# Optimization experiments

Hardware: AMD Instinct MI355X
Metric: run time of the kernel (lower is better)

Reference implementation:

```python
import numpy as np
import jax
import jax.numpy as jnp
from jax import lax

D_MODEL = 1024
BATCH = 4
SEQ = 8192
DEPTH = 1

HEAD_DIM = 64
NSA_HEADS = 8
NSA_KV_HEADS = 2
NSA_GROUP = NSA_HEADS // NSA_KV_HEADS
MOBA_HEADS = 8
D_NSA = NSA_HEADS * HEAD_DIM
D_NSA_KV = NSA_KV_HEADS * HEAD_DIM
D_MOBA = MOBA_HEADS * HEAD_DIM
D_MIX = D_NSA + D_MOBA
N_NSA_BRANCHES = 3
ROPE_THETA = 500000.0
ROPE_DIM = HEAD_DIM // 4
CMP_BLOCK = 32
CMP_STRIDE = 16
CMP_HIDDEN = 4 * HEAD_DIM
SEL_BLOCK = 64
SEL_TOPK = 16
WINDOW = 512
NSA_Q_CHUNK = 64
MOBA_BLOCK = 256
MOBA_TOPK = 3
MOBA_Q_CHUNK = 32
LN_EPS = 1e-5
DEEPNORM_ALPHA = (2.0 * DEPTH) ** 0.25
DEEPNORM_BETA = (8.0 * DEPTH) ** -0.25
NEG_BIG = -1e30
POS_BIG = 1e30

PROJ_SIZES = (D_NSA, D_NSA_KV, D_NSA_KV, D_NSA_KV, D_NSA_KV, D_NSA_KV, D_NSA_KV,
              N_NSA_BRANCHES * NSA_HEADS, D_NSA, D_MOBA, D_MOBA, D_MOBA, D_MOBA)
VALUE_SLOTS = (2, 4, 6, 11)
D_PROJ = sum(PROJ_SIZES)
PROJ_OFFSETS = tuple(int(o) for o in np.cumsum(PROJ_SIZES)[:-1])


def rope_tables(T):
    inv_freq = ROPE_THETA ** (-jnp.arange(0, ROPE_DIM, 2, dtype=jnp.float32) / ROPE_DIM)
    ang = jnp.arange(T, dtype=jnp.float32)[:, None] * inv_freq[None, :]
    return jnp.cos(ang), jnp.sin(ang)


def partial_rope(x, cos, sin):
    half = ROPE_DIM // 2
    xr = x[..., :ROPE_DIM].astype(jnp.float32)
    x1, x2 = xr[..., :half], xr[..., half:]
    c = cos[None, :, None, :]
    s = sin[None, :, None, :]
    rot = jnp.concatenate([x1 * c - x2 * s, x2 * c + x1 * s], axis=-1).astype(x.dtype)
    return jnp.concatenate([rot, x[..., ROPE_DIM:]], axis=-1)


def masked_softmax(s, mask):
    s = jnp.where(mask, s.astype(jnp.float32), NEG_BIG)
    m = jnp.max(s, axis=-1, keepdims=True)
    e = jnp.where(mask, jnp.exp(s - m), 0.0)
    d = jnp.sum(e, axis=-1, keepdims=True)
    return e / jnp.where(d > 0, d, 1.0)


def layer_norm(h, gain, bias):
    hf = h.astype(jnp.float32)
    mu = jnp.mean(hf, axis=-1, keepdims=True)
    var = jnp.mean(jnp.square(hf - mu), axis=-1, keepdims=True)
    y = (hf - mu) * lax.rsqrt(var + LN_EPS) * gain.astype(jnp.float32) + bias.astype(jnp.float32)
    return y.astype(h.dtype)


def gather_blocks(blocks, idx):
    return jax.vmap(jax.vmap(lambda bl, ix: bl[ix]))(blocks, idx)


def compress(kv, pos, w1, b1, w2):
    B, T, G, d = kv.shape
    n_per = CMP_BLOCK // CMP_STRIDE
    nc0 = T // CMP_STRIDE
    nc = nc0 - n_per + 1
    ch = kv.reshape(B, nc0, CMP_STRIDE, G, d)
    blocks = jnp.concatenate([ch[:, i:i + nc] for i in range(n_per)], axis=2)
    blocks = blocks + pos[None, None, :, None, :]
    flat = blocks.transpose(0, 3, 1, 2, 4).reshape(B, G, nc, CMP_BLOCK * d)
    return jax.nn.silu(flat @ w1 + b1) @ w2


def nsa_attention(q, k_cmp, v_cmp, k_slc, v_slc, k_win, v_win, gate_logits,
                  cmp_pos_k, cmp_w1_k, cmp_b1_k, cmp_w2_k,
                  cmp_pos_v, cmp_w1_v, cmp_b1_v, cmp_w2_v, cos, sin):
    B, T = q.shape[0], q.shape[1]
    G, R, d = NSA_KV_HEADS, NSA_GROUP, HEAD_DIM
    scale = d ** -0.5

    def to_groups(a):
        return a.reshape(B, T, G, R, d).transpose(0, 2, 3, 1, 4)

    q_raw = to_groups(q)
    q_rot = to_groups(partial_rope(q, cos, sin))

    kc = compress(k_cmp, cmp_pos_k, cmp_w1_k, cmp_b1_k, cmp_w2_k)
    vc = compress(v_cmp, cmp_pos_v, cmp_w1_v, cmp_b1_v, cmp_w2_v)
    nc = kc.shape[2]
    ns = T // SEL_BLOCK
    ks = partial_rope(k_slc, cos, sin).transpose(0, 2, 1, 3).reshape(B, G, ns, SEL_BLOCK, d)
    vs = v_slc.transpose(0, 2, 1, 3).reshape(B, G, ns, SEL_BLOCK, d)
    pad = ((0, 0), (0, 0), (WINDOW, 0), (0, 0))
    kw = jnp.pad(partial_rope(k_win, cos, sin).transpose(0, 2, 1, 3), pad)
    vw = jnp.pad(v_win.transpose(0, 2, 1, 3), pad)
    gates = jax.nn.sigmoid(gate_logits.astype(jnp.float32)).reshape(B, T, G, R, N_NSA_BRANCHES)
    gates = gates.transpose(0, 2, 3, 1, 4)

    c_start = jnp.arange(nc)[:, None] * CMP_STRIDE
    s_start = jnp.arange(ns)[None, :] * SEL_BLOCK
    overlap = ((c_start < s_start + SEL_BLOCK) & (c_start + CMP_BLOCK > s_start)).astype(jnp.float32)
    cmp_end = jnp.arange(nc) * CMP_STRIDE + CMP_BLOCK - 1
    n_sel = min(SEL_TOPK, ns)
    Qc = NSA_Q_CHUNK
    blk_ids = jnp.arange(ns)

    def chunk(c):
        s0 = c * Qc
        t = s0 + jnp.arange(Qc)
        qr = lax.dynamic_slice_in_dim(q_rot, s0, Qc, axis=3)
        qn = lax.dynamic_slice_in_dim(q_raw, s0, Qc, axis=3)
        g = lax.dynamic_slice_in_dim(gates, s0, Qc, axis=3)

        sc = jnp.einsum('bghqd,bgcd->bghqc', qn, kc) * scale
        pc = masked_softmax(sc, cmp_end[None, :] <= t[:, None])
        o_cmp = jnp.einsum('bghqc,bgcd->bghqd', pc.astype(vc.dtype), vc)

        imp = jnp.einsum('bghqc,cs->bgqs', pc, overlap)
        qblk = (t // SEL_BLOCK)[:, None]
        forced = (blk_ids[None, :] == 0) | (blk_ids[None, :] == qblk) | (blk_ids[None, :] == qblk - 1)
        imp = jnp.where(forced, POS_BIG, jnp.where(blk_ids[None, :] > qblk, NEG_BIG, imp))
        _, idx = lax.top_k(imp, n_sel)
        gk = gather_blocks(ks, idx)
        gv = gather_blocks(vs, idx)
        kpos = idx[..., None] * SEL_BLOCK + jnp.arange(SEL_BLOCK)
        ms = (kpos <= t[None, None, :, None, None]).reshape(B, G, 1, Qc, n_sel * SEL_BLOCK)
        ss = jnp.einsum('bghqd,bgqnld->bghqnl', qr, gk) * scale
        ps = masked_softmax(ss.reshape(B, G, R, Qc, n_sel * SEL_BLOCK), ms)
        ps = ps.reshape(ss.shape).astype(gv.dtype)
        o_slc = jnp.einsum('bghqnl,bgqnld->bghqd', ps, gv)

        kwin = lax.dynamic_slice_in_dim(kw, s0, Qc + WINDOW, axis=2)
        vwin = lax.dynamic_slice_in_dim(vw, s0, Qc + WINDOW, axis=2)
        kpos_w = (s0 - WINDOW + jnp.arange(Qc + WINDOW))[None, :]
        mw = (kpos_w <= t[:, None]) & (kpos_w > t[:, None] - WINDOW) & (kpos_w >= 0)
        sw = jnp.einsum('bghqd,bgkd->bghqk', qr, kwin) * scale
        pw = masked_softmax(sw, mw).astype(vwin.dtype)
        o_win = jnp.einsum('bghqk,bgkd->bghqd', pw, vwin)

        o = g[..., 0:1] * o_cmp + g[..., 1:2] * o_slc + g[..., 2:3] * o_win
        return o.astype(q.dtype)

    out = lax.map(chunk, jnp.arange(T // Qc))
    return out.transpose(1, 0, 4, 2, 3, 5).reshape(B, T, D_NSA)


def moba_attention(q, k, v, cos, sin):
    B, T = q.shape[0], q.shape[1]
    H, d, MB = MOBA_HEADS, HEAD_DIM, MOBA_BLOCK
    scale = d ** -0.5
    nb = max(-(-T // MB), 2)
    Tp = nb * MB
    pad = ((0, 0), (0, Tp - T), (0, 0), (0, 0))
    qp = jnp.pad(partial_rope(q, cos, sin), pad).transpose(0, 2, 1, 3)
    kp = jnp.pad(partial_rope(k, cos, sin), pad).transpose(0, 2, 1, 3)
    vp = jnp.pad(v, pad).transpose(0, 2, 1, 3)
    kb = kp.reshape(B, H, nb, MB, d)
    vb = vp.reshape(B, H, nb, MB, d)
    kmean = jnp.mean(kb.astype(jnp.float32), axis=3)
    k_top = min(MOBA_TOPK, nb - 1)
    Qc = MOBA_Q_CHUNK
    blk_ids = jnp.arange(nb)

    def chunk(c):
        s0 = c * Qc
        own = s0 // MB
        t = s0 + jnp.arange(Qc)
        qc = lax.dynamic_slice_in_dim(qp, s0, Qc, axis=2)
        sg = jnp.einsum('bhqd,bhnd->bhqn', qc.astype(jnp.float32), kmean)
        sg = jnp.where(blk_ids < own, sg, NEG_BIG)
        _, idx = lax.top_k(sg, k_top)
        valid = idx < own
        gk = gather_blocks(kb, idx)
        gv = gather_blocks(vb, idx)
        sp = jnp.einsum('bhqd,bhqnld->bhqnl', qc, gk).reshape(B, H, Qc, k_top * MB)
        mp = jnp.broadcast_to(valid[..., None], (B, H, Qc, k_top, MB)).reshape(B, H, Qc, k_top * MB)
        ko = lax.dynamic_slice_in_dim(kp, own * MB, MB, axis=2)
        vo = lax.dynamic_slice_in_dim(vp, own * MB, MB, axis=2)
        so = jnp.einsum('bhqd,bhld->bhql', qc, ko)
        mo = jnp.broadcast_to((own * MB + jnp.arange(MB))[None, :] <= t[:, None], so.shape)
        s = jnp.concatenate([sp, so], axis=-1) * scale
        m = jnp.concatenate([mp, mo], axis=-1)
        p = masked_softmax(s, m).astype(v.dtype)
        pp = p[..., :k_top * MB].reshape(B, H, Qc, k_top, MB)
        o = jnp.einsum('bhqnl,bhqnld->bhqd', pp, gv) + jnp.einsum('bhql,bhld->bhqd', p[..., k_top * MB:], vo)
        return o.astype(q.dtype)

    out = lax.map(chunk, jnp.arange(Tp // Qc))
    return out.transpose(1, 0, 3, 2, 4).reshape(B, Tp, D_MOBA)[:, :T]


def hybrid_layer(x, w_in, cmp_pos_k, cmp_w1_k, cmp_b1_k, cmp_w2_k,
                 cmp_pos_v, cmp_w1_v, cmp_b1_v, cmp_w2_v, w_out, ln_gain, ln_bias, cos, sin):
    B, T, _ = x.shape
    proj = x @ w_in
    (nsa_q, nsa_kc, nsa_vc, nsa_ks, nsa_vs, nsa_kw, nsa_vw, nsa_g, nsa_z,
     moba_q, moba_k, moba_v, moba_z) = jnp.split(proj, list(PROJ_OFFSETS), axis=-1)

    def heads(a, h):
        return a.reshape(B, T, h, HEAD_DIM)

    y_nsa = nsa_attention(heads(nsa_q, NSA_HEADS),
                          heads(nsa_kc, NSA_KV_HEADS), heads(nsa_vc, NSA_KV_HEADS),
                          heads(nsa_ks, NSA_KV_HEADS), heads(nsa_vs, NSA_KV_HEADS),
                          heads(nsa_kw, NSA_KV_HEADS), heads(nsa_vw, NSA_KV_HEADS),
                          nsa_g, cmp_pos_k, cmp_w1_k, cmp_b1_k, cmp_w2_k,
                          cmp_pos_v, cmp_w1_v, cmp_b1_v, cmp_w2_v, cos, sin)
    y_moba = moba_attention(heads(moba_q, MOBA_HEADS), heads(moba_k, MOBA_HEADS),
                            heads(moba_v, MOBA_HEADS), cos, sin)
    y = jnp.concatenate([y_nsa * jax.nn.silu(nsa_z), y_moba * jax.nn.silu(moba_z)], axis=-1)
    sub = y @ w_out
    return layer_norm(DEEPNORM_ALPHA * x + sub, ln_gain, ln_bias)


def setup_inputs(seed: int = 0) -> dict:
    key = jax.random.key(seed)
    ks = jax.random.split(key, 13)
    f32 = jnp.float32
    col_scale = np.ones((D_PROJ,), np.float32)
    starts = (0,) + PROJ_OFFSETS
    for slot in VALUE_SLOTS:
# ... rest of the reference not shown
```

## Files before the change

kernel.hip:

```cpp
#include <hip/hip_runtime.h>
#include <hip/hip_cooperative_groups.h>
#include <cstdio>
#include <cstdint>
namespace cg = cooperative_groups;
#define DI __device__ __forceinline__
namespace pg8 {
#define PG8_LAS __attribute__((address_space(3)))
typedef unsigned short bf16_t;
typedef short bf16x8 __attribute__((ext_vector_type(8)));
typedef float f32x4 __attribute__((ext_vector_type(4)));
typedef unsigned u32x4 __attribute__((ext_vector_type(4)));
constexpr int BM = 256, BK = 64, HALF = 128, HTB = HALF * BK * 2  , STAGE_BYTES = 8 * HTB, NXCD = 8, WGM = 8;

__host__ __device__ __forceinline__ int lds_byte(int r, int c) { const int st = (r >> 4) * 2 + (c >> 5), rr = r & 15, cc = c & 31, ob = rr * 64 + cc * 2; return st * 1024 + (ob ^ (((ob >> 9) & 1) << 5)); }
__host__ __device__ __forceinline__ void stage_rc(int b, int& R, int& C) { const int st = b / 1024, sb = b % 1024, swz = sb ^ (((sb >> 9) & 1) << 5); R = (st >> 1) * 16 + swz / 64; C = (st & 1) * 32 + (swz % 64) / 2; }
__host__ __device__ __forceinline__ int perm32(int rho) { const int n = rho >> 4, i = rho & 15; return 8 * (i >> 2) + 4 * n + (i & 3); }

struct Unit { int pm, pn; };
struct Gemm { const bf16_t* A; const bf16_t* Bt; int M, N, K; };

struct StaticOrder {
    int nM, nN, nwg, G, c;
    __host__ __device__ void init(int M, int N, int G_, int c_) { nM = M / BM; nN = N / BM; nwg = nM * nN; G = G_; c = c_; }
    __host__ __device__ bool next(int i, Unit& u) const {
// ... 475 lines not shown
    l += xhalf(l);
    { const float f = l > 0.f ? g1 / l : 0.f;
#pragma unroll
      for (int r = 0; r < 16; ++r) { otl[r * 512] += f * o[0][r]; otl[(16 + r) * 512] += f * o[1][r]; } }
    const bf16_t* kw = P.KW() + (size_t)(b * 2 + g) * SEQ * 64; const bf16_t* vw = P.VW() + (size_t)(b * 2 + g) * SEQ * 64;
    const int j0 = c > 8 ? c - 8 : 0;
    mneg = 0.f; has = false; l = 0.f; zero2(o);
    TILE_LOOP(c - j0 + 1, kw + (size_t)(j0 + i) * 4096, vw + (size_t)(j0 + i) * 4096, true,
              { const int base = 64 * (j0 + i); klo = tq - 511 - base; khi = tq - base; },
              tile_online2(slot, qr, klo, khi, mneg, has, l, o, lane, r32, hi));
    l += xhalf(l);
    { const float f = l > 0.f ? g2 / l : 0.f;
#pragma unroll
      for (int r = 0; r < 16; ++r) { o[0][r] = otl[r * 512] + f * o[0][r]; o[1][r] = otl[(16 + r) * 512] + f * o[1][r]; } }
    write_y(o, 1.0f, P.ZS() + row * 1024 + H * 64, P.Y() + row * 1024 + H * 64, hi);
}
constexpr int LCAP = 8192;
DI void moba_select_item(const AP& P, lptr lds, int b, int h, int own, int wid, int lane, int tid) {
    const int r32 = lane & 31, hi = lane >> 5;
    const int tq = 256 * own + 32 * wid + r32, bh = b * 8 + h;
    unsigned bits = 0u;
    if (own <= 3) bits = (1u << own) - 1u;
    else {
        bf16x8 qr[4]; load_q(qr, P.MQ() + ((size_t)bh * SEQ + tq) * 64, hi);
        { const int j = tid >> 4, d4 = (tid & 15) * 4;
          const f32x4 km = *(const f32x4*)(P.KM() + ((size_t)bh * 32 + j) * 64 + d4);
          const unsigned h01 = pg8::cvtpk(km[0], km[1]), h23 = pg8::cvtpk(km[2], km[3]);
          const unsigned l01 = pg8::cvtpk(km[0] - bf_lo(h01), km[1] - bf_hi(h01)), l23 = pg8::cvtpk(km[2] - bf_lo(h23), km[3] - bf_hi(h23));
          const int off = (d4 >> 3) * 1024 + j * 16 + (d4 & 7) * 2;
          *(LAS u32x2*)(lds + off) = (u32x2){h01, h23}; *(LAS u32x2*)(lds + 16384 + off) = (u32x2){l01, l23}; }
        __syncthreads();
        f32x16 sg;
#pragma unroll
        for (int r = 0; r < 16; ++r) sg[r] = 0.f;
        { lcptr kb = lds + hi * 1024 + r32 * 16;
#pragma unroll
          for (int d0 = 0; d0 < 4; ++d0) { const bf16x8 a = *(const LAS bf16x8*)(kb + d0 * 2048), a2 = *(const LAS bf16x8*)(kb + 16384 + d0 * 2048); sg = MFMA32(a, qr[d0], sg); sg = MFMA32(a2, qr[d0], sg); } }
#pragma unroll
        for (int r = 0; r < 16; ++r) if (crow(r, hi) >= own) sg[r] = -INFINITY;
#pragma unroll
        for (int rd = 0; rd < 3; ++rd) {
            float best = sg[0]; int bj = crow(0, hi);
#pragma unroll
            for (int r = 1; r < 16; ++r) if (sg[r] > best) { best = sg[r]; bj = crow(r, hi); }
            const float ob = xhalf(best); const int oj = __shfl_xor(bj, 32);
            if (ob > best || (ob == best && oj < bj)) { best = ob; bj = oj; }
            if (best > -INFINITY) bits |= 1u << bj;
#pragma unroll
            for (int r = 0; r < 16; ++r) if (crow(r, hi) == bj) sg[r] = -INFINITY;
        }
        __syncthreads();
    }
    unsigned* cnt = P.CNT() + bh * 32; unsigned* list = P.LIST() + (size_t)bh * 32 * LCAP;
    LAS unsigned* wcnt = (LAS unsigned*)(lds + 32768);
    LAS unsigned* gbase = (LAS unsigned*)(lds + 32768 + 1024);
    for (int j = 0; j < own; ++j) {
        const unsigned long long mask = __ballot((hi == 0) && ((bits >> j) & 1u));
        if (lane == 0) wcnt[wid * 32 + j] = (unsigned)__popcll(mask);
    }
    __syncthreads();
    if (tid < own) {
        unsigned run = 0u;
#pragma unroll
        for (int w = 0; w < 8; ++w) { const unsigned c = wcnt[w * 32 + tid]; wcnt[w * 32 + tid] = run; run += c; }
        gbase[tid] = run ? atomicAdd(cnt + tid, run) : 0u;
    }
    __syncthreads();
    for (int j = 0; j < own; ++j) {
        const bool sel = (hi == 0) && ((bits >> j) & 1u);
        const unsigned long long mask = __ballot(sel);
        if (sel) list[(size_t)j * LCAP + gbase[j] + wcnt[wid * 32 + j] + __popcll(mask & ((1ull << lane) - 1ull))] = ((unsigned)tq << 2) | (unsigned)__popc(bits & ((1u << j) - 1u));
    }
    __syncthreads();
}
DI void moba_past_item(const AP& P, lptr lds, int bhj, int g, int wid, int lane) {
    const int r32 = lane & 31, hi = lane >> 5, bh = bhj >> 5, j = bhj & 31;
    const unsigned cnt = P.CNT()[bhj], idx = 256u * g + 32u * wid + r32;
    const bool valid = idx < cnt;
    const unsigned e = P.LIST()[(size_t)bhj * LCAP + (valid ? idx : 256u * g)];
    const int tq = (int)(e >> 2), slot = (int)(e & 3u);
    bf16x8 qr[4]; load_q(qr, P.MQ() + ((size_t)bh * SEQ + tq) * 64, hi);
    const bf16_t* mk = P.MK() + ((size_t)bh * SEQ + 256 * j) * 64; const bf16_t* mv = P.MV() + ((size_t)bh * SEQ + 256 * j) * 64;
    float mneg = 0.f, l = 0.f; bool has = false; f32x16 o[2]; zero2(o);
    TILE_LOOP(4, mk + (size_t)i * 4096, mv + (size_t)i * 4096, true, { klo = 0; khi = valid ? 63 : -1; }, tile_online2(slot, qr, klo, khi, mneg, has, l, o, lane, r32, hi));
    l += xhalf(l);
    if (valid) {
        const size_t prow = ((size_t)bh * SEQ + tq) * 3 + slot;
        bf16_t* po = P.PO() + prow * 64;
#pragma unroll
        for (int dh = 0; dh < 2; ++dh)
#pragma unroll
            for (int gq = 0; gq < 4; ++gq) { u32x2 w; w.x = pg8::cvtpk(o[dh][4 * gq], o[dh][4 * gq + 1]); w.y = pg8::cvtpk(o[dh][4 * gq + 2], o[dh][4 * gq + 3]); *(u32x2*)(po + 32 * dh + 8 * gq + 4 * hi) = w; }
        if (hi == 0) { float* pm = (float*)P.PML() + prow * 2; pm[0] = -mneg; pm[1] = l; }
    }
}
DI void moba_own_item(const AP& P, lptr lds, int b, int h, int own, int wid, int lane) {
    const int r32 = lane & 31, hi = lane >> 5;
    const int tq = 256 * own + 32 * wid + r32, bh = b * 8 + h;
    const size_t hb = (size_t)bh * SEQ * 64;
    const size_t row = (size_t)b * SEQ + tq;
    bf16x8 qr[4]; load_q(qr, P.MQ() + hb + (size_t)tq * 64, hi);
    float mneg = 0.f, l = 0.f; bool has = false; f32x16 o[2]; zero2(o);
    const int np = own < 3 ? own : 3;
    if (np > 0) {
        const size_t prow = ((size_t)bh * SEQ + tq) * 3;
        const float* pm = P.PML() + prow * 2;
        float mm[3], ll[3];
#pragma unroll
        for (int s = 0; s < 3; ++s) { mm[s] = s < np ? pm[2 * s] : -INFINITY; ll[s] = s < np ? pm[2 * s + 1] : 0.f; }
        const float mx = fmaxf(fmaxf(mm[0], mm[1]), mm[2]);
        mneg = -mx; has = true;
#pragma unroll
        for (int s = 0; s < 3; ++s) if (s < np) {
            const float w = __builtin_amdgcn_exp2f(mm[s] - mx);
            if (hi == 0) l += ll[s] * w;
            const bf16_t* po = P.PO() + (prow + s) * 64;
#pragma unroll
            for (int dh = 0; dh < 2; ++dh)
#pragma unroll
                for (int gq = 0; gq < 4; ++gq) { const u32x2 z = *(const u32x2*)(po + 32 * dh + 8 * gq + 4 * hi);
                    o[dh][4 * gq] += w * bf_lo(z.x); o[dh][4 * gq + 1] += w * bf_hi(z.x); o[dh][4 * gq + 2] += w * bf_lo(z.y); o[dh][4 * gq + 3] += w * bf_hi(z.y); }
        }
    }
    const bf16_t* mk = P.MK() + hb + (size_t)own * 256 * 64; const bf16_t* mv = P.MV() + hb + (size_t)own * 256 * 64;
    TILE_LOOP(4, mk + (size_t)i * 4096, mv + (size_t)i * 4096, true, { klo = 0; khi = 32 * wid + r32 - 64 * i; }, tile_online2(slot, qr, klo, khi, mneg, has, l, o, lane, r32, hi));
    l += xhalf(l);
    write_y(o, l > 0.f ? 1.0f / l : 0.f, P.ZS() + row * 1024 + 512 + h * 64, P.Y() + row * 1024 + 512 + h * 64, hi);
}
}
using att::lptr; using att::lcptr;
using pg8::bf16_t; using pg8::bf16x8; using pg8::u32x4; using pg8::f32x4;
constexpr int NWAVES = 8, NTHREADS = 512;
constexpr int BATCH = 4, T = 8192, DM = 1024, M = BATCH * T;
constexpr int NPROJ = 4096;
constexpr float LN_EPS = 1e-5f;
constexpr size_t MiB = 1u << 20;
constexpr size_t WS_CTL = 0;
constexpr size_t WS_ROPE = 1 * MiB;
constexpr size_t WS_B1P = WS_ROPE + 512 * 1024;
constexpr size_t WS_KM = 2 * MiB;
constexpr size_t WS_KCC = WS_KM + 256 * 1024;
constexpr size_t WS_VCC = WS_KCC + 512 * 1024;
constexpr size_t WS_W2T = WS_VCC + 512 * 1024;
constexpr size_t WS_W1T = 4 * MiB;
constexpr size_t WS_WOT = 6 * MiB;
constexpr size_t WS_WT = 8 * MiB;
constexpr size_t WS_XB = 16 * MiB;
constexpr size_t WS_Y = WS_XB;
constexpr size_t WS_QN = 80 * MiB, WS_QR = 112 * MiB;
constexpr size_t WS_KC = 144 * MiB, WS_VC = 152 * MiB, WS_KS = 160 * MiB, WS_VS = 168 * MiB, WS_KW = 176 * MiB, WS_VW = 184 * MiB;
constexpr size_t WS_ZS = 192 * MiB;
constexpr size_t WS_MQ = 256 * MiB, WS_MK = 288 * MiB, WS_MV = 320 * MiB;
constexpr size_t WS_GT = 352 * MiB;
constexpr size_t WS_LIST = 356 * MiB;
constexpr size_t WS_PO = 388 * MiB;
constexpr size_t WS_PML = 484 * MiB;
constexpr size_t WS_END = 490 * MiB;
constexpr int CW_CNT = 8192;
constexpr int LDS_BYTES = 136192;
constexpr int LDS_MISC = 135168;
constexpr int CW_BAR = 1024; static_assert(1024 + 3456 <= 8192, "barrier words below the list counters");

static_assert(WS_QN == (80ull << 20) && WS_QR == (112ull << 20) && WS_KCC == (2ull << 20) + 256 * 1024 && WS_VCC == (2ull << 20) + 768 * 1024 && WS_KS == (160ull << 20) && WS_VS == (168ull << 20) && WS_KW == (176ull << 20) && WS_VW == (184ull << 20) && WS_ZS == (192ull << 20) && WS_MQ == (256ull << 20) && WS_MK == (288ull << 20) && WS_MV == (320ull << 20) && WS_GT == (352ull << 20) && WS_KM == (2ull << 20) && WS_Y == (16ull << 20) && WS_KC == (144ull << 20) && WS_VC == (152ull << 20) && WS_ROPE == (1ull << 20) && WS_CTL + CW_CNT * 4 == 32768 && WS_LIST == (356ull << 20) && WS_PO == (388ull << 20) && WS_PML == (484ull << 20), "AP / EpiProj offsets");
struct Args { const float* in[13]; float* out; unsigned char* ws; int ph_lo, ph_hi, rep, pad; };

DI unsigned pk2(float lo, float hi) { return pg8::cvtpk(lo, hi); }
template <class Map> DI void transpose_item(const float* W, int ldw, Map srccol, bf16_t* WT, int K, LAS float* scr, int kb, int nb, int lane) {
    const int k0 = 64 * kb, n0 = 32 * nb; const int sc = srccol(n0 + (lane & 31));
#pragma unroll 8
    for (int i = 0; i < 32; ++i) { const int kk = 2 * i + (lane >> 5); scr[kk * 33 + (lane & 31)] = sc >= 0 ? W[(size_t)(k0 + kk) * ldw + sc] : 0.f; }
    asm volatile("s_waitcnt lgkmcnt(0)" ::: "memory");
    const int c = lane & 7;
#pragma unroll
    for (int j = 0; j < 4; ++j) { const int n = (lane >> 3) + 8 * j; const LAS float* s = scr + (8 * c) * 33 + n;
        u32x4 o; o.x = pk2(s[0 * 33], s[1 * 33]); o.y = pk2(s[2 * 33], s[3 * 33]); o.z = pk2(s[4 * 33], s[5 * 33]); o.w = pk2(s[6 * 33], s[7 * 33]);
        *(u32x4*)(WT + (size_t)(n0 + n) * K + k0 + 8 * c) = o; }
    asm volatile("s_waitcnt lgkmcnt(0)" ::: "memory");
}
struct MapIdent { DI int operator()(int n) const { return n; } };
struct MapProj { DI int operator()(int n) const { return n < 1280 ? n : n < 3840 ? n + 24 : n < 3864 ? n - 2560 : -1; } };
DI float wave_sum(float v) {
#pragma unroll
    for (int o = 1; o < 64; o <<= 1) v += __shfl_xor(v, o);
    return v;
}
DI void sincos_d(double a, double& s, double& c) {
    const double q = __builtin_rint(a * 0.63661977236758134308);
    double r = __builtin_fma(-q, 1.57079632679489655800e+00, a); r = __builtin_fma(-q, 6.12323399573676603587e-17, r);
    const double r2 = r * r;
    double ps = -1.0 / 1307674368000.0; ps = ps * r2 + 1.0 / 6227020800.0; ps = ps * r2 - 1.0 / 39916800.0; ps = ps * r2 + 1.0 / 362880.0; ps = ps * r2 - 1.0 / 5040.0; ps = ps * r2 + 1.0 / 120.0; ps = ps * r2 - 1.0 / 6.0; ps = ps * r2 * r + r;
    double pc = 1.0 / 20922789888000.0; pc = pc * r2 - 1.0 / 87178291200.0; pc = pc * r2 + 1.0 / 479001600.0; pc = pc * r2 - 1.0 / 3628800.0; pc = pc * r2 + 1.0 / 40320.0; pc = pc * r2 - 1.0 / 720.0; pc = pc * r2 + 1.0 / 24.0; pc = pc * r2 - 0.5; pc = pc * r2 + 1.0;
    const int qi = (int)((long long)q & 3);
    s = (qi == 0) ? ps : (qi == 1) ? pc : (qi == 2) ? -ps : -pc;
    c = (qi == 0) ? pc : (qi == 1) ? -ps : (qi == 2) ? -pc : ps;
}
#define XB_TMO      128
#define XB_XCNT(j)  (256  + 64 * (j))
#define XB_XSUB(j)  (1280 + 64 * (j))
#define XB_XGEN(j)  (2304 + 64 * (j))
#define XB_TOP      3328
#define XB_TOPGEN   3392
#define XCD_BAR_WORDS 3456
#define XB_SPIN_CAP (1u << 18)

__device__ __forceinline__ unsigned xb_ld(unsigned* p)              { return __hip_atomic_load(p, __ATOMIC_RELAXED, __HIP_MEMORY_SCOPE_AGENT); }
__device__ __forceinline__ unsigned xb_add(unsigned* p, unsigned v) { return __hip_atomic_fetch_add(p, v, __ATOMIC_RELAXED, __HIP_MEMORY_SCOPE_AGENT); }
__device__ __forceinline__ unsigned xb_xcc_id() { return (unsigned)__builtin_amdgcn_s_getreg((3 << 11) | 20) & 0xFu; }
#define XB_SPIN(cond, bar) do { unsigned _sp = 0; while (cond) { __builtin_amdgcn_s_sleep(1); \
    if ((++_sp & 255u) == 0u) { if (xb_ld(&(bar)[XB_TMO])) break; if (_sp > XB_SPIN_CAP) { atomicAdd(&(bar)[XB_TMO], 1u); break; } } } } while (0)

struct XcdBarrier {
    unsigned* bar; unsigned x;
    volatile LAS unsigned* st;
};

__device__ __forceinline__ XcdBarrier xcd_barrier_post(unsigned* bar, volatile LAS unsigned* st) {
    XcdBarrier b; b.bar = bar; b.x = xb_xcc_id(); b.st = st;
    if (threadIdx.x == 0) (void)xb_add(&bar[XB_XCNT(b.x)], 1u);
    return b;
}
__device__ __forceinline__ void xcd_barrier_complete(unsigned* bar, unsigned x, unsigned& nloc, unsigned& nx) {
    const unsigned G = gridDim.x * gridDim.y * gridDim.z;
    unsigned sum, cnt, mine, sp = 0u;
    for (;;) {
        sum = 0u; cnt = 0u; mine = 0u;
#pragma unroll
        for (unsigned j = 0; j < 16; ++j) { const unsigned c = xb_ld(&bar[XB_XCNT(j)]); sum += c; cnt += (c > 0u) ? 1u : 0u; mine = (j == x) ? c : mine; }
        if (sum == G) break;
        __builtin_amdgcn_s_sleep(1);
        if ((++sp & 255u) == 0u) { if (xb_ld(&bar[XB_TMO])) break; if (sp > XB_SPIN_CAP) { atomicAdd(&bar[XB_TMO], 1u); break; } }
    }
    nloc = mine > 0u ? mine : 1u; nx = cnt > 0u ? cnt : 1u;
}

__device__ __forceinline__ void xcd_barrier(const XcdBarrier& b) {
    asm volatile("s_waitcnt vmcnt(0)" ::: "memory");
    __syncthreads();
    if (threadIdx.x == 0) {
        unsigned* bar = b.bar;
        __builtin_amdgcn_s_waitcnt(0);
        unsigned nloc = b.st[0], nx = b.st[1];
        if (nloc == 0u) { xcd_barrier_complete(bar, b.x, nloc, nx); b.st[0] = nloc; b.st[1] = nx; }
        const unsigned old = xb_add(&bar[XB_XSUB(b.x)], 1u);
        const unsigned gen = old / nloc;
        if (old + 1u == (gen + 1u) * nloc) {
            __builtin_amdgcn_fence(__ATOMIC_RELEASE, "agent");
            asm volatile("s_waitcnt vmcnt(0)" ::: "memory");
            const unsigned og = xb_add(&bar[XB_TOP], 1u);
            const unsigned tg = og / nx;
            if (og + 1u == (tg + 1u) * nx) xb_add(&bar[XB_TOPGEN], 1u);
            else XB_SPIN(xb_ld(&bar[XB_TOPGEN]) == tg, bar);
            __builtin_amdgcn_fence(__ATOMIC_ACQUIRE, "agent");
            xb_add(&bar[XB_XGEN(b.x)], 1u);
            asm volatile("s_waitcnt vmcnt(0)" ::: "memory");
        } else {
            XB_SPIN(xb_ld(&bar[XB_XGEN(b.x)]) == gen, bar);
            __builtin_amdgcn_fence(__ATOMIC_ACQUIRE, "agent");
            asm volatile("s_waitcnt vmcnt(0)" ::: "memory");
        }
    }
    __syncthreads();
}

struct Frame { lptr lds; int tid, lane, wave, G, bx; };

DI void p0_prep(const Args& a, const Frame& F) {
    unsigned char* ws = a.ws;
    LAS float* scr = (LAS float*)(F.lds + F.wave * 16384);
    const int gw = F.bx * NWAVES + F.wave, NGW = F.G * NWAVES;
    if (F.bx == 0) { for (int i = F.tid; i < CW_CNT + 1024; i += NTHREADS) ((unsigned*)(ws + WS_CTL))[i] = 0u; }
    constexpr int I0 = 16 * 128, I1 = 16 * 32, I2 = 32 * 8, I3 = 4 * 2, I4 = 128;
    constexpr int NITEMS = I0 + I1 + 2 * I2 + 2 * I3 + I4;
    for (int it = gw; it < NITEMS; it += NGW) {
        int r = it;
        if (r < I0) { transpose_item(a.in[1], 3864, MapProj(), (bf16_t*)(ws + WS_WT), 1024, scr, r / 128, r % 128, F.lane); continue; } r -= I0;
        if (r < I1) { transpose_item(a.in[10], 1024, MapIdent(), (bf16_t*)(ws + WS_WOT), 1024, scr, r / 32, r % 32, F.lane); continue; } r -= I1;
        if (r < 2 * I2) { const int kv = r / I2; r %= I2; transpose_item(a.in[kv ? 7 : 3], 256, MapIdent(), (bf16_t*)(ws + WS_W1T) + (size_t)kv * 256 * 2048, 2048, scr, r / 8, r % 8, F.lane); continue; } r -= 2 * I2;
        if (r < 2 * I3) { const int kv = r / I3; r %= I3; transpose_item(a.in[kv ? 9 : 5], 64, MapIdent(), (bf16_t*)(ws + WS_W2T) + (size_t)kv * 64 * 256, 256, scr, r / 2, r % 2, F.lane); continue; } r -= 2 * I3;
        {
            float* pp = (float*)(ws + WS_B1P) + (size_t)r * 512;
#pragma unroll
            for (int e = 0; e < 8; ++e) { const int idx = e * 64 + F.lane, kv = idx >> 8, n = idx & 255; const float* pos = a.in[kv ? 6 : 2]; const float* w1 = a.in[kv ? 7 : 3];
                float s = 0.f;
#pragma unroll
                for (int k = 0; k < 16; ++k) s += pos[16 * r + k] * w1[(size_t)(16 * r + k) * 256 + n];
                pp[idx] = s; }
        }
    }
    { const f32x4* x4 = (const f32x4*)a.in[0]; u32x4* xb = (u32x4*)(ws + WS_XB); const size_t n8 = (size_t)M * DM / 8, stride = (size_t)F.G * NTHREADS;
      for (size_t i = (size_t)F.bx * NTHREADS + F.tid; i < n8; i += stride) { const f32x4 v0 = x4[2 * i], v1 = x4[2 * i + 1]; u32x4 o; o.x = pk2(v0[0], v0[1]); o.y = pk2(v0[2], v0[3]); o.z = pk2(v1[0], v1[1]); o.w = pk2(v1[2], v1[3]); xb[i] = o; } }
    { float* rp = (float*)(ws + WS_ROPE);
      for (int i = F.bx * NTHREADS + F.tid; i < T * 8; i += F.G * NTHREADS) { const int t = i >> 3, f = i & 7;
          const float invf = f == 0 ? 1.0f : f == 1 ? 0.19392274f : f == 2 ? 0.03760603f : f == 3 ? 0.0072926646f : f == 4 ? 0.0014142136f : f == 5 ? 0.0002742482f : f == 6 ? 5.318296e-05f : 1.0313386e-05f;
          const float ang = (float)t * invf; double s, c; sincos_d((double)ang, s, c);
          rp[t * 16 + f] = (float)c; rp[t * 16 + 8 + f] = (float)s; } }
}
DI void p2_compress_item(const Args& a, const Frame& F, int item) {
    unsigned char* ws = a.ws;
    const int kv = item >> 7, bg = (item >> 4) & 7, ib = item & 15;
    const bf16_t* src = (const bf16_t*)(ws + (kv ? WS_VC : WS_KC)) + (size_t)bg * T * 64;
    const bf16_t* w1t = (const bf16_t*)(ws + WS_W1T) + (size_t)kv * 256 * 2048;
    const bf16_t* w2t = (const bf16_t*)(ws + WS_W2T) + (size_t)kv * 64 * 256;
    bf16_t* dst = (bf16_t*)(ws + (kv ? WS_VCC : WS_KCC)) + (size_t)bg * 512 * 64;
    LAS float* b1p = (LAS float*)(F.lds);
    LAS float* red = (LAS float*)(F.lds + 1024);
    LAS bf16_t* Hs = (LAS bf16_t*)(F.lds + 4096);
    const int lane = F.lane, wid = F.wave, r32 = lane & 31, hi = lane >> 5;
    { const int n = F.tid & 255, half = F.tid >> 8; const float* pp = (const float*)(ws + WS_B1P) + kv * 256 + n; float s = 0.f;
#pragma unroll 16
      for (int j = 0; j < 64; ++j) s += pp[(size_t)(half * 64 + j) * 512];
      red[half * 256 + n] = s; }
    att::f32x16 acc0;
#pragma unroll
    for (int r = 0; r < 16; ++r) acc0[r] = 0.f;
    { int i0 = 32 * ib + r32; i0 = i0 < 510 ? i0 : 510;
      const bf16_t* a0p = src + (size_t)i0 * 16 * 64 + 8 * hi; const bf16_t* bp = w1t + (size_t)(32 * wid + r32) * 2048 + 8 * hi;
      for (int s0 = 0; s0 < 128; s0 += 8) {
          bf16x8 fa[8], fb[8];
#pragma unroll
          for (int u = 0; u < 8; ++u) { fa[u] = *(const bf16x8*)(a0p + 16 * (s0 + u)); fb[u] = *(const bf16x8*)(bp + 16 * (s0 + u)); }
#pragma unroll
          for (int u = 0; u < 8; ++u) acc0 = MFMA32(fa[u], fb[u], acc0);
      } }
    __syncthreads();
    if (F.tid < 256) b1p[F.tid] = red[F.tid] + red[256 + F.tid] + a.in[kv ? 8 : 4][F.tid];
    __syncthreads();
    { const int n = 32 * wid + r32; const float bb = b1p[n];
#pragma unroll
      for (int r = 0; r < 16; ++r) { const int i = att::crow(r, hi); Hs[i * 264 + n] = (bf16_t)(pg8::cvtpk(pg8::silu_f(acc0[r] + bb), 0.f) & 0xffffu); } }
    __syncthreads();
    if (wid < 2) {
        const int ct = wid; att::f32x16 acc2;
#pragma unroll
        for (int r = 0; r < 16; ++r) acc2[r] = 0.f;
#pragma unroll
        for (int s = 0; s < 16; ++s) { const bf16x8 fa = *(const LAS bf16x8*)(Hs + r32 * 264 + 16 * s + 8 * hi), fb = *(const bf16x8*)(w2t + (size_t)(32 * ct + r32) * 256 + 16 * s + 8 * hi);
            acc2 = MFMA32(fa, fb, acc2); }
#pragma unroll
        for (int r = 0; r < 16; ++r) { const int i = 32 * ib + att::crow(r, hi); dst[(size_t)i * 64 + 32 * ct + r32] = (bf16_t)(pg8::cvtpk(acc2[r], 0.f) & 0xffffu); }
    }
    __syncthreads();
}
DI void p2_kmean_item(const Args& a, const Frame& F, int item) {
    const bf16_t* mk = (const bf16_t*)(a.ws + WS_MK) + (size_t)item * 256 * 64;
    const int c = F.lane & 7, rg = F.lane >> 3; float s[8];
#pragma unroll
    for (int i = 0; i < 8; ++i) s[i] = 0.f;
#pragma unroll 4
    for (int p = 0; p < 32; ++p) { const u32x4 v = *(const u32x4*)(mk + (size_t)(8 * p + rg) * 64 + 8 * c);
        s[0] += att::bf_lo(v.x); s[1] += att::bf_hi(v.x); s[2] += att::bf_lo(v.y); s[3] += att::bf_hi(v.y); s[4] += att::bf_lo(v.z); s[5] += att::bf_hi(v.z); s[6] += att::bf_lo(v.w); s[7] += att::bf_hi(v.w); }
#pragma unroll
    for (int i = 0; i < 8; ++i) { s[i] += __shfl_xor(s[i], 8); s[i] += __shfl_xor(s[i], 16); s[i] += __shfl_xor(s[i], 32); }
    if (rg == 0) { float* o = (float*)(a.ws + WS_KM) + (size_t)item * 64 + 8 * c;
        *(f32x4*)o = (f32x4){s[0], s[1], s[2], s[3]} * (1.0f / 256.0f); *(f32x4*)(o + 4) = (f32x4){s[4], s[5], s[6], s[7]} * (1.0f / 256.0f); }
}
DI void p5_ln(const Args& a, const Frame& F) {
    const int gw = F.bx * NWAVES + F.wave, NGW = F.G * NWAVES;
    const f32x4* gn = (const f32x4*)a.in[11] + F.lane; const f32x4* bs = (const f32x4*)a.in[12] + F.lane;
    for (int r = gw; r < M; r += NGW) {
        f32x4* xr = (f32x4*)(a.out + (size_t)r * DM) + F.lane; f32x4 v[4]; float s = 0.f;
#pragma unroll
        for (int j = 0; j < 4; ++j) { v[j] = xr[64 * j]; s += (v[j][0] + v[j][1]) + (v[j][2] + v[j][3]); }
        const float mean = wave_sum(s) * (1.0f / DM); float s2 = 0.f;
#pragma unroll
        for (int j = 0; j < 4; ++j) { v[j] = v[j] - mean; s2 += (v[j][0] * v[j][0] + v[j][1] * v[j][1]) + (v[j][2] * v[j][2] + v[j][3] * v[j][3]); }
        const float rstd = 1.0f / sqrtf(wave_sum(s2) * (1.0f / DM) + LN_EPS);
#pragma unroll
        for (int j = 0; j < 4; ++j) xr[64 * j] = v[j] * rstd * gn[64 * j] + bs[64 * j];
    }
}
__global__ void __launch_bounds__(NTHREADS, 2) hymba_fwd(Args args) {
    extern __shared__ __attribute__((aligned(16))) unsigned char lds_raw[];
    cg::grid_group grid = cg::this_grid();
    Frame F; F.lds = (lptr)lds_raw; F.tid = threadIdx.x; F.lane = F.tid & 63; F.wave = __builtin_amdgcn_readfirstlane(F.tid >> 6); F.G = gridDim.x; F.bx = blockIdx.x;
    unsigned char* ws = args.ws;
    const int lo = args.ph_lo, hi = args.ph_hi;
    if (F.tid < 2) ((LAS unsigned*)(F.lds + LDS_MISC))[F.tid] = 0u;
    __syncthreads();
    XcdBarrier xbar; xbar.bar = nullptr; xbar.x = 0; xbar.st = nullptr;
#define IN(k) (lo <= (k) && (k) < hi)
#define SEAM(k) do { if (IN(k) && IN((k) + 1)) { if ((k) == 0 || !USE_XCD_BARRIER) grid.sync(); else xcd_barrier(xbar); } } while (0)
#ifndef USE_XCD_BARRIER
#define USE_XCD_BARRIER 1
#endif
#ifndef REPEAT_MASK
#define REPEAT_MASK 0
#endif
#define NREP(k) (((REPEAT_MASK) >> (k)) & 1 ? 2 : 1)
    for (int rep = 0; rep < NREP(0); ++rep) { if (rep) { if (USE_XCD_BARRIER) xcd_barrier(xbar); else grid.sync(); }
    if (IN(0)) { p0_prep(args, F); }
    }
    SEAM(0);
    if (USE_XCD_BARRIER && IN(0) && IN(1)) xbar = xcd_barrier_post((unsigned*)(ws + WS_CTL) + CW_BAR, (volatile LAS unsigned*)(F.lds + LDS_MISC));
    for (int rep = 0; rep < NREP(1); ++rep) { if (rep) { if (USE_XCD_BARRIER) xcd_barrier(xbar); else grid.sync(); }
    if (IN(1)) {
        pg8::Gemm g{(const bf16_t*)(ws + WS_XB), (const bf16_t*)(ws + WS_WT), M, NPROJ, DM}; pg8::StaticOrder S; S.init(M, NPROJ, F.G, F.bx);
        pg8::EpiProj E{ws};
        pg8::gemm_phase<pg8::EpiProj, pg8::StaticOrder, true, true>((PG8_LAS unsigned char*)F.lds, g, S, E);
    }
    }
    SEAM(1);
    for (int rep = 0; rep < NREP(2); ++rep) { if (rep) { if (USE_XCD_BARRIER) xcd_barrier(xbar); else grid.sync(); }
    if (IN(2)) {
        for (int it = F.bx * NWAVES + F.wave; it < 1024; it += F.G * NWAVES) p2_kmean_item(args, F, it);
        for (int it = F.bx; it < 256; it += F.G) p2_compress_item(args, F, it);
    }
    }
    SEAM(2);
    const att::AP P{ws};
    if (IN(3)) {
        for (int it = F.bx; it < 1024; it += F.G) { const int own = it & 31, bh = it >> 5; if (own > 0) att::moba_select_item(P, F.lds, bh >> 3, bh & 7, own, F.wave, F.lane, F.tid); }
    }
    SEAM(3);
    for (int rep = 0; rep < NREP(4); ++rep) { if (rep) { if (USE_XCD_BARRIER) xcd_barrier(xbar); else grid.sync(); }
    if (IN(4)) {
        LAS unsigned* pre = (LAS unsigned*)(F.lds + 70656);
        LAS unsigned* qw = (LAS unsigned*)(F.lds + 66560);
        if (F.wave == 0) {
            const unsigned* cnt = P.CNT(); unsigned loc[16]; unsigned s = 0u;
#pragma unroll
            for (int k = 0; k < 16; ++k) { loc[k] = (cnt[16 * F.lane + k] + 255u) >> 8; s += loc[k]; }
            unsigned inc = s;
#pragma unroll
            for (int o = 1; o < 64; o <<= 1) { const unsigned v = __shfl_up(inc, o); if (F.lane >= o) inc += v; }
            unsigned run = inc - s;
#pragma unroll
            for (int k = 0; k < 16; ++k) { pre[16 * F.lane + k] = run; run += loc[k]; }
            if (F.lane == 63) pre[1024] = run;
        }
        __syncthreads();
        const unsigned ntot = pre[1024];
        unsigned* qctr = (unsigned*)(ws + WS_CTL) + 8 + rep + args.rep;
        for (;;) {
            if (F.tid == 0) *qw = atomicAdd(qctr, 1u);
            __syncthreads();
            const unsigned n = *qw;
            __syncthreads();
            if (n >= ntot) break;
            int lo_ = 0, hi_ = 1024;
            while (hi_ - lo_ > 1) { const int mid = (lo_ + hi_) >> 1; if (pre[mid] <= n) lo_ = mid; else hi_ = mid; }
            att::moba_past_item(P, F.lds, lo_, (int)(n - pre[lo_]), F.wave, F.lane);
        }
    }
    }
    SEAM(4);
    for (int rep = 0; rep < NREP(5); ++rep) { if (rep) { if (USE_XCD_BARRIER) xcd_barrier(xbar); else grid.sync(); }
    if (IN(5)) {
        unsigned* qctr = (unsigned*)(ws + WS_CTL) + rep + args.rep;
        LAS unsigned* qw = (LAS unsigned*)(F.lds + 66560);
        for (;;) {
            if (F.tid == 0) *qw = atomicAdd(qctr, 1u);
            __syncthreads();
            const unsigned n = *qw;
            __syncthreads();
            if (n >= 2048u) break;
            if (n < 1024u) { const int c = 127 - (int)(n >> 3), bg = (int)(n & 7); att::nsa_item(P, F.lds, bg >> 1, bg & 1, c, F.wave, F.lane); }
            else { const unsigned k = n - 1024u; const int own = 31 - (int)(k >> 5), bh = (int)(k & 31); att::moba_own_item(P, F.lds, bh >> 3, bh & 7, own, F.wave, F.lane); }
        }
    }
    }
    SEAM(5);
    for (int rep = 0; rep < NREP(6); ++rep) { if (rep) { if (USE_XCD_BARRIER) xcd_barrier(xbar); else grid.sync(); }
    if (IN(6)) {
        pg8::Gemm g{(const bf16_t*)(ws + WS_Y), (const bf16_t*)(ws + WS_WOT), M, DM, DM}; pg8::StaticOrder S; S.init(M, DM, F.G, F.bx);
        pg8::EpiOut E{args.in[0], args.out, 1.189207115002721f};
        pg8::gemm_phase<pg8::EpiOut, pg8::StaticOrder, true, true>((PG8_LAS unsigned char*)F.lds, g, S, E);
    }
    SEAM(6);
    if (IN(7)) p5_ln(args, F);
    }
#undef IN
#undef SEAM
}
#ifndef N_LAUNCHES
#define N_LAUNCHES 1
#endif
extern "C" void kernel_launch(void* const* d_in, const int* in_sizes, int n_in, void* d_out, int out_size, void* d_ws, size_t ws_size, hipStream_t stream) {
    static int grid = 0;
    if (grid == 0) {
        if (n_in != 13 || in_sizes[0] != M * DM || out_size != M * DM || ws_size < WS_END) { fprintf(stderr, "kernel_launch: unexpected shapes (n_in %d, in0 %d, out %d, ws %zu)\n", n_in, n_in > 0 ? in_sizes[0] : -1, out_size, ws_size); grid = -1; return; }
        int dev = 0, cus = 0, per_cu = 0;
        (void)hipGetDevice(&dev); (void)hipDeviceGetAttribute(&cus, hipDeviceAttributeMultiprocessorCount, dev);
        if (hipFuncSetAttribute((const void*)hymba_fwd, hipFuncAttributeMaxDynamicSharedMemorySize, LDS_BYTES) != hipSuccess) { fprintf(stderr, "kernel_launch: hipFuncSetAttribute failed\n"); grid = -1; return; }
        if (hipOccupancyMaxActiveBlocksPerMultiprocessor(&per_cu, (const void*)hymba_fwd, NTHREADS, LDS_BYTES) != hipSuccess || per_cu < 1) { fprintf(stderr, "kernel_launch: occupancy query failed (%d)\n", per_cu); (void)hipGetLastError(); per_cu = 1; }
        grid = cus * (per_cu < 1 ? 1 : 1);
    }
    if (grid < 0) return;
    Args a{};
    for (int i = 0; i < 13; ++i) a.in[i] = (const float*)d_in[i];
    a.out = (float*)d_out; a.ws = (unsigned char*)d_ws;
#if N_LAUNCHES == 1
    a.ph_lo = 0; a.ph_hi = 8;
    void* kargs[] = {&a};
    hipError_t e = hipLaunchCooperativeKernel((const void*)hymba_fwd, dim3(grid), dim3(NTHREADS), kargs, LDS_BYTES, stream);
    if (e != hipSuccess) fprintf(stderr, "cooperative launch failed: %s (grid %d)\n", hipGetErrorString(e), grid);
#ifdef PROBE_RELAUNCH
    a.ph_lo = PROBE_RELAUNCH; a.ph_hi = PROBE_RELAUNCH_END; a.rep = 1;
    (void)hipLaunchCooperativeKernel((const void*)hymba_fwd, dim3(grid), dim3(NTHREADS), kargs, LDS_BYTES, stream);
#endif
#else
    for (int p = 0; p < 8; ++p) { a.ph_lo = p; a.ph_hi = p + 1; hipLaunchKernelGGL(hymba_fwd, dim3(grid), dim3(NTHREADS), LDS_BYTES, stream, a); }
#endif
}
```

Before: 1.447 ms.

## Stage compression MLP operands through double-buffered swizzled LDS tiles

The first GEMM of the compression MLP (blocks of 32 rows times 2048 against 256 hidden units) used to have every wave read its A and B fragments directly from global memory with strided loads. Now the workgroup cooperatively loads 64-wide K tiles of W1 and the input rows into a double-buffered, XOR-swizzled LDS region. Each next tile is prefetched into registers while MFMAs run on the current one. This aims to coalesce global reads and share the A tile across waves, at the cost of a barrier per K step and about 76KB of extra LDS, which may reduce occupancy.

```diff
diff --git a/kernel.hip b/kernel.hip
--- a/kernel.hip
+++ b/kernel.hip
@@ -801,28 +801,45 @@
     const bf16_t* w1t = (const bf16_t*)(ws + WS_W1T) + (size_t)kv * 256 * 2048;
     const bf16_t* w2t = (const bf16_t*)(ws + WS_W2T) + (size_t)kv * 64 * 256;
     bf16_t* dst = (bf16_t*)(ws + (kv ? WS_VCC : WS_KCC)) + (size_t)bg * 512 * 64;
-    LAS float* b1p = (LAS float*)(F.lds);
-    LAS float* red = (LAS float*)(F.lds + 1024);
-    LAS bf16_t* Hs = (LAS bf16_t*)(F.lds + 4096);
-    const int lane = F.lane, wid = F.wave, r32 = lane & 31, hi = lane >> 5;
-    { const int n = F.tid & 255, half = F.tid >> 8; const float* pp = (const float*)(ws + WS_B1P) + kv * 256 + n; float s = 0.f;
+    const int lane = F.lane, wid = F.wave, tid = F.tid, r32 = lane & 31, hi = lane >> 5;
+    LAS float* b1p = (LAS float*)(F.lds + 73728);
+    LAS float* red = (LAS float*)(F.lds + 74752);
+    LAS bf16_t* Hs = (LAS bf16_t*)(F.lds + 76800);
+    { const int n = tid & 255, half = tid >> 8; const float* pp = (const float*)(ws + WS_B1P) + kv * 256 + n; float s = 0.f;
 #pragma unroll 16
       for (int j = 0; j < 64; ++j) s += pp[(size_t)(half * 64 + j) * 512];
       red[half * 256 + n] = s; }
+    const int prow = tid >> 3, pc = tid & 7;
+    const bf16_t* bsrc = w1t + (size_t)prow * 2048 + pc * 8;
+    int ia = 32 * ib + prow; ia = ia < 510 ? ia : 510;
+    const bf16_t* asrc = src + (size_t)ia * 1024 + pc * 8;
+    const int wofs = prow * 128 + ((pc ^ ((prow >> 1) & 7)) * 16);
+    u32x4 rb[4], ra;
+#define P2_LOAD(tt) do { _Pragma("unroll") for (int q = 0; q < 4; ++q) rb[q] = *(const u32x4*)(bsrc + (size_t)q * 64 * 2048 + (tt) * 64); if (tid < 256) ra = *(const u32x4*)(asrc + (tt) * 64); } while (0)
+#define P2_WRITE(buf) do { lptr base_ = F.lds + (buf) * 36864; _Pragma("unroll") for (int q = 0; q < 4; ++q) *(LAS u32x4*)(base_ + q * 8192 + wofs) = rb[q]; if (tid < 256) *(LAS u32x4*)(base_ + 32768 + wofs) = ra; } while (0)
     att::f32x16 acc0;
 #pragma unroll
     for (int r = 0; r < 16; ++r) acc0[r] = 0.f;
-    { int i0 = 32 * ib + r32; i0 = i0 < 510 ? i0 : 510;
-      const bf16_t* a0p = src + (size_t)i0 * 16 * 64 + 8 * hi; const bf16_t* bp = w1t + (size_t)(32 * wid + r32) * 2048 + 8 * hi;
-      for (int s0 = 0; s0 < 128; s0 += 8) {
-          bf16x8 fa[8], fb[8];
-#pragma unroll
-          for (int u = 0; u < 8; ++u) { fa[u] = *(const bf16x8*)(a0p + 16 * (s0 + u)); fb[u] = *(const bf16x8*)(bp + 16 * (s0 + u)); }
-#pragma unroll
-          for (int u = 0; u < 8; ++u) acc0 = MFMA32(fa[u], fb[u], acc0);
-      } }
-    __syncthreads();
-    if (F.tid < 256) b1p[F.tid] = red[F.tid] + red[256 + F.tid] + a.in[kv ? 8 : 4][F.tid];
+    ra = (u32x4){0u, 0u, 0u, 0u};
+    P2_LOAD(0); P2_WRITE(0); __syncthreads();
+    const int arow = r32, brow = 32 * wid + r32;
+    const int aswz = (arow >> 1) & 7, bswz = (brow >> 1) & 7;
+    for (int tt = 0; tt < 32; ++tt) {
+        if (tt + 1 < 32) P2_LOAD(tt + 1);
+        lcptr base = F.lds + (tt & 1) * 36864;
+#pragma unroll
+        for (int ks = 0; ks < 4; ++ks) {
+            const int c = 2 * ks + hi;
+            const bf16x8 fa = *(const LAS bf16x8*)(base + 32768 + arow * 128 + ((c ^ aswz) * 16));
+            const bf16x8 fb = *(const LAS bf16x8*)(base + brow * 128 + ((c ^ bswz) * 16));
+            acc0 = MFMA32(fa, fb, acc0);
+        }
+        if (tt + 1 < 32) P2_WRITE((tt + 1) & 1);
+        __syncthreads();
+    }
+#undef P2_LOAD
+#undef P2_WRITE
+    if (tid < 256) b1p[tid] = red[tid] + red[256 + tid] + a.in[kv ? 8 : 4][tid];
     __syncthreads();
     { const int n = 32 * wid + r32; const float bb = b1p[n];
 #pragma unroll
```

New measurement: 1.408 ms (median of 2 runs). 1.03x faster.
